# Optimization experiments

Measured on AMD Instinct MI355X. Metric: run time of the kernel, lower is better.

## Reference

```python
import jax, jax.numpy as jnp
from jax import lax
import numpy as np

D_MODEL = 1024
BATCH = 8
SEQ = 4096
DEPTH = 1

GRID_W = 64
CTX_LEN = 256
EPS = 1e-6
ROPE_THETA = 10000.0
V_HEAD_DIM = 128
QK_NOPE_DIM = 128
QK_ROPE_DIM = 64
Q_LORA_RANK = 256
KV_LORA_RANK = 256
MLA_HEADS = D_MODEL // (2 * V_HEAD_DIM)
MLA_WIDTH = MLA_HEADS * V_HEAD_DIM
QK_HEAD_DIM = QK_NOPE_DIM + QK_ROPE_DIM
Q_BLOCK = 128
HGRN_KEY_DIM = 128
HGRN_VAL_DIM = 128
HGRN_HEADS = D_MODEL // (2 * HGRN_VAL_DIM)
HGRN_WIDTH = HGRN_HEADS * HGRN_KEY_DIM
CHUNK = 64
MIX_WIDTH = MLA_WIDTH + HGRN_HEADS * HGRN_VAL_DIM
IN_SIZES = (Q_LORA_RANK, KV_LORA_RANK, QK_ROPE_DIM,
            HGRN_WIDTH, HGRN_WIDTH, HGRN_WIDTH, HGRN_WIDTH, HGRN_WIDTH)
IN_COLS = sum(IN_SIZES)
D_FF = -(-8 * D_MODEL // (3 * 256)) * 256


def rmsnorm(x, g):
    x32 = x.astype(jnp.float32)
    y = x32 * lax.rsqrt(jnp.mean(x32 * x32, axis=-1, keepdims=True) + EPS)
    return (y * g.astype(jnp.float32)).astype(x.dtype)


def modulate(h, shift, scale):
    return h * (1.0 + scale) + shift


def axial_rope_2d(n):
    rows = n // GRID_W
    row = jnp.broadcast_to(jnp.arange(rows)[:, None], (rows, GRID_W)).reshape(n)
    col = jnp.broadcast_to(jnp.arange(GRID_W)[None, :], (rows, GRID_W)).reshape(n)
    axis_dim = QK_ROPE_DIM // 2
    inv = 1.0 / (ROPE_THETA ** (jnp.arange(0, axis_dim, 2, dtype=jnp.float32) / axis_dim))
    ang = jnp.concatenate([row.astype(jnp.float32)[:, None] * inv,
                           col.astype(jnp.float32)[:, None] * inv], axis=-1)
    return jnp.cos(ang), jnp.sin(ang)


def apply_rope(x, cos, sin):
    if x.ndim == 4:
        cos, sin = cos[:, None, :], sin[:, None, :]
    nf = QK_ROPE_DIM // 4
    x32 = x.astype(jnp.float32)
    outs = []
    for a in range(2):
        xa = x32[..., a * 2 * nf:(a + 1) * 2 * nf]
        c, s = cos[..., a * nf:(a + 1) * nf], sin[..., a * nf:(a + 1) * nf]
        x1, x2 = xa[..., :nf], xa[..., nf:]
        outs.append(jnp.concatenate([x1 * c - x2 * s, x2 * c + x1 * s], axis=-1))
    return jnp.concatenate(outs, axis=-1).astype(x.dtype)


def attend_blocks(q, k, v):
    B, N, H, dq = q.shape
    nb = N // Q_BLOCK
    scale = 1.0 / float(np.sqrt(dq))
    qb = jnp.moveaxis(q.reshape(B, nb, Q_BLOCK, H, dq), 1, 0)

    def one(qblk):
        s = jnp.einsum('bqhd,bkhd->bhqk', qblk, k).astype(jnp.float32) * scale
        p = jax.nn.softmax(s, axis=-1).astype(v.dtype)
        return jnp.einsum('bhqk,bkhd->bqhd', p, v)

    o = lax.map(one, qb)
    return jnp.moveaxis(o, 0, 1).reshape(B, N, H, v.shape[-1])


def gla_chunked(q, k, v, log_f, s0):
    B, T, H, dk = q.shape
    dv = v.shape[-1]
    nc = T // CHUNK

    def to_chunks(t):
        return jnp.moveaxis(t.reshape(B, nc, CHUNK, H, t.shape[-1]), 1, 0)

    mask = jnp.tril(jnp.ones((CHUNK, CHUNK), dtype=bool))

    def step(S, inp):
        qc, kc, vc, gc = inp
        b = jnp.cumsum(gc, axis=1)
        b_ref = b[:, CHUNK // 2 - 1][:, None]
        b_last = b[:, -1]
        o_inter = jnp.einsum('bchk,bhkv->bchv', qc * jnp.exp(b), S)
        A = jnp.einsum('bthk,bshk->bhts', qc * jnp.exp(b - b_ref), kc * jnp.exp(b_ref - b))
        A = jnp.where(mask, A, 0.0)
        o_intra = jnp.einsum('bhts,bshv->bthv', A, vc)
        S_new = jnp.exp(b_last)[..., None] * S + jnp.einsum(
            'bshk,bshv->bhkv', kc * jnp.exp(b_last[:, None] - b), vc)
        return S_new, o_inter + o_intra

    s_fin, o = lax.scan(step, s0, (to_chunks(q), to_chunks(k), to_chunks(v), to_chunks(log_f)))
    return s_fin, jnp.moveaxis(o, 0, 1).reshape(B, T, H, dv)


def scan_direction(q, k, v, log_f, s0, reverse):
    if reverse:
        q, k, v, log_f = (jnp.flip(t, axis=1) for t in (q, k, v, log_f))
    s_fin, o = gla_chunked(q, k, v, log_f, s0)
    if reverse:
        o = jnp.flip(o, axis=1)
    return s_fin, o


def token_mixer(h_lat, h_ctx, cos, sin, layer, w_in, g_qn, w_uq, g_kvn, w_ukv,
                lb_fwd, lb_bwd, g_on, w_out, with_ctx_out):
    B, N, _ = h_lat.shape
    L = h_ctx.shape[1]
    offs = [int(v) for v in np.cumsum(IN_SIZES)[:-1]]
    cq_l, ckv_l, kpe_l, hq_l, hi_l, hg_l, ff_l, fb_l = jnp.split(h_lat @ w_in, offs, axis=-1)
    cq_c, ckv_c, kpe_c, hq_c, hi_c, hg_c, ff_c, fb_c = jnp.split(h_ctx @ w_in, offs, axis=-1)

    def mla_q(cq, n):
        q = (rmsnorm(cq, g_qn) @ w_uq).reshape(B, n, MLA_HEADS, QK_HEAD_DIM)
        return q[..., :QK_NOPE_DIM], q[..., QK_NOPE_DIM:]

    def mla_kv(ckv, n):
        kv = (rmsnorm(ckv, g_kvn) @ w_ukv).reshape(B, n, MLA_HEADS, QK_NOPE_DIM + V_HEAD_DIM)
        return kv[..., :QK_NOPE_DIM], kv[..., QK_NOPE_DIM:]

    def full_k(k_nope, k_pe, n):
        k_pe = jnp.broadcast_to(k_pe[:, :, None, :], (B, n, MLA_HEADS, QK_ROPE_DIM))
        return jnp.concatenate([k_nope, k_pe], axis=-1)

    qn_l, qr_l = mla_q(cq_l, N)
    q_lat = jnp.concatenate([qn_l, apply_rope(qr_l, cos, sin)], axis=-1)
    kn_l, v_l = mla_kv(ckv_l, N)
    k_lat = full_k(kn_l, apply_rope(kpe_l, cos, sin), N)
    kn_c, v_c = mla_kv(ckv_c, L)
    k_ctx = full_k(kn_c, kpe_c, L)
    K = jnp.concatenate([k_ctx, k_lat], axis=1)
    V = jnp.concatenate([v_c, v_l], axis=1)
    o_mla_lat = attend_blocks(q_lat, K, V).reshape(B, N, MLA_WIDTH)

    def heads(t, n):
        return t.astype(jnp.float32).reshape(B, n, HGRN_HEADS, HGRN_KEY_DIM)

    def gates(fraw, lb_tab, n):
        lb = jnp.cumsum(jax.nn.softmax(lb_tab.astype(jnp.float32), axis=0), axis=0)[layer]
        f = lb + (1.0 - lb) * jax.nn.sigmoid(fraw.astype(jnp.float32))
        return heads(1.0 - f, n), heads(jnp.log(f), n)

    s0 = jnp.zeros((B, HGRN_HEADS, HGRN_KEY_DIM, HGRN_VAL_DIM), jnp.float32)
    q_hl, v_hl = heads(hq_l, N), heads(hi_l, N)
    q_hc, v_hc = heads(hq_c, L), heads(hi_c, L)
    o_h_lat = 0.0
    o_h_ctx = 0.0
    for fr_l, fr_c, lb_tab, rev in ((ff_l, ff_c, lb_fwd, False), (fb_l, fb_c, lb_bwd, True)):
        k_c, lf_c = gates(fr_c, lb_tab, L)
        s_ctx, o_c = scan_direction(q_hc, k_c, v_hc, lf_c, s0, rev)
        k_l, lf_l = gates(fr_l, lb_tab, N)
        _, o_l = scan_direction(q_hl, k_l, v_hl, lf_l, s_ctx, rev)
        o_h_lat = o_h_lat + o_l
        o_h_ctx = o_h_ctx + o_c

    def hgrn_out(o, hg, n):
        o = rmsnorm(o, g_on).astype(hg.dtype).reshape(B, n, HGRN_HEADS * HGRN_VAL_DIM)
        return o * jax.nn.silu(hg)

    lat_out = jnp.concatenate([o_mla_lat, hgrn_out(o_h_lat, hg_l, N)], axis=-1) @ w_out
    if not with_ctx_out:
        return lat_out, None
    qn_c, qr_c = mla_q(cq_c, L)
    q_ctx = jnp.concatenate([qn_c, qr_c], axis=-1)
    o_mla_ctx = attend_blocks(q_ctx, k_ctx, v_c).reshape(B, L, MLA_WIDTH)
    ctx_out = jnp.concatenate([o_mla_ctx, hgrn_out(o_h_ctx, hg_c, L)], axis=-1) @ w_out
    return lat_out, ctx_out


def swiglu(h, w_gate, w_up, w_down):
    return (jax.nn.silu(h @ w_gate) * (h @ w_up)) @ w_down


def setup_inputs(seed: int = 0) -> dict:
    key = jax.random.key(seed)
    ks = jax.random.split(key, 24)

    def nrm(k, shape, scale):
        return jax.random.normal(k, shape, jnp.float32) * scale

    def gain(k, shape):
        return 1.0 + nrm(k, shape, 0.05)

    return {
        "x": nrm(ks[0], (BATCH, SEQ, D_MODEL), 1.0),
        "c": nrm(ks[1], (BATCH, D_MODEL), 1.0),
        "ctx": nrm(ks[2], (BATCH, CTX_LEN, D_MODEL), 1.0),
        "c_ctx": nrm(ks[3], (D_MODEL,), 1.0),
        "w_mod": nrm(ks[4], (DEPTH, D_MODEL, 6 * D_MODEL), 0.5 * D_MODEL ** -0.5),
        "b_mod": nrm(ks[5], (DEPTH, 6 * D_MODEL), 0.02),
        "g_norm_mix": gain(ks[6], (DEPTH, D_MODEL)),
        "g_norm_ffn": gain(ks[7], (DEPTH, D_MODEL)),
        "w_in": nrm(ks[8], (DEPTH, D_MODEL, IN_COLS), D_MODEL ** -0.5),
        "g_q_norm": gain(ks[9], (DEPTH, Q_LORA_RANK)),
        "w_uq": nrm(ks[10], (DEPTH, Q_LORA_RANK, MLA_HEADS * QK_HEAD_DIM), Q_LORA_RANK ** -0.5),
        "g_kv_norm": gain(ks[11], (DEPTH, KV_LORA_RANK)),
        "w_ukv": nrm(ks[12], (DEPTH, KV_LORA_RANK, MLA_HEADS * (QK_NOPE_DIM + V_HEAD_DIM)), KV_LORA_RANK ** -0.5),
        "lb_fwd": nrm(ks[13], (DEPTH + 1, HGRN_WIDTH), 0.1),
        "lb_bwd": nrm(ks[14], (DEPTH + 1, HGRN_WIDTH), 0.1),
        "g_hgrn_norm": gain(ks[15], (DEPTH, HGRN_VAL_DIM)),
        "w_out": nrm(ks[16], (DEPTH, MIX_WIDTH, D_MODEL), MIX_WIDTH ** -0.5),
        "w_gate": nrm(ks[17], (DEPTH, D_MODEL, D_FF), D_MODEL ** -0.5),
        "w_up": nrm(ks[18], (DEPTH, D_MODEL, D_FF), D_MODEL ** -0.5),
        "w_down": nrm(ks[19], (DEPTH, D_FF, D_MODEL), D_FF ** -0.5),
        "g_final": gain(ks[20], (D_MODEL,)),
    }


def reference(x, c, ctx, c_ctx, w_mod, b_mod, g_norm_mix, g_norm_ffn, w_in, g_q_norm, w_uq,
              g_kv_norm, w_ukv, lb_fwd, lb_bwd, g_hgrn_norm, w_out, w_gate, w_up, w_down, g_final):
    N = x.shape[1]
    cos, sin = axial_rope_2d(N)
    for layer in range(DEPTH):
        mod = jax.nn.silu(c) @ w_mod[layer] + b_mod[layer]
        sh1, sc1, gt1, sh2, sc2, gt2 = jnp.split(mod[:, None, :], 6, axis=-1)
        mod_c = jax.nn.silu(c_ctx) @ w_mod[layer] + b_mod[layer]
        csh1, csc1, cgt1, csh2, csc2, cgt2 = jnp.split(mod_c, 6, axis=-1)
        update_ctx = layer < DEPTH - 1

        h = modulate(rmsnorm(x, g_norm_mix[layer]), sh1, sc1)
        hc = modulate(rmsnorm(ctx, g_norm_mix[layer]), csh1, csc1)
        mix_lat, mix_ctx = token_mixer(h, hc, cos, sin, layer, w_in[layer], g_q_norm[layer],
                                       w_uq[layer], g_kv_norm[layer], w_ukv[layer],
                                       lb_fwd, lb_bwd, g_hgrn_norm[layer], w_out[layer], update_ctx)
        x = x + gt1 * mix_lat
        h2 = modulate(rmsnorm(x, g_norm_ffn[layer]), sh2, sc2)
        x = x + gt2 * swiglu(h2, w_gate[layer], w_up[layer], w_down[layer])
        if update_ctx:
            ctx = ctx + cgt1 * mix_ctx
            hc2 = modulate(rmsnorm(ctx, g_norm_ffn[layer]), csh2, csc2)
            ctx = ctx + cgt2 * swiglu(hc2, w_gate[layer], w_up[layer], w_down[layer])
    return rmsnorm(x, g_final)
```

## Files before the change

### kernel.hip

```cpp
#include <hip/hip_runtime.h>
#include <hip/hip_cooperative_groups.h>
#include <hip/hip_bf16.h>
#include <cstdio>
#include <cstdint>
namespace cg = cooperative_groups;
namespace pg8 {
#define PG8_LAS __attribute__((address_space(3)))
typedef unsigned short bf16_t;
typedef short bf16x8 __attribute__((ext_vector_type(8)));
typedef float f32x4 __attribute__((ext_vector_type(4)));
typedef unsigned u32x4 __attribute__((ext_vector_type(4)));
constexpr int BM = 256, BK = 64, HALF = 128, HTB = HALF * BK * 2  , STAGE_BYTES = 8 * HTB, NXCD = 8, WGM = 8;

__host__ __device__ __forceinline__ int lds_byte(int r, int c) { const int st = (r >> 4) * 2 + (c >> 5), rr = r & 15, cc = c & 31, ob = rr * 64 + cc * 2; return st * 1024 + (ob ^ (((ob >> 9) & 1) << 5)); }
__host__ __device__ __forceinline__ void stage_rc(int b, int& R, int& C) { const int st = b / 1024, sb = b % 1024, swz = sb ^ (((sb >> 9) & 1) << 5); R = (st >> 1) * 16 + swz / 64; C = (st & 1) * 32 + (swz % 64) / 2; }
__host__ __device__ __forceinline__ int perm32(int rho) { const int n = rho >> 4, i = rho & 15; return 8 * (i >> 2) + 4 * n + (i & 3); }

struct Unit { int pm, pn; };
struct Gemm { const bf16_t* A; const bf16_t* Bt; int M, N, K; };

struct StaticOrder {
    int nM, nN, nwg, G, c;
    __host__ __device__ void init(int M, int N, int G_, int c_) { nM = M / BM; nN = N / BM; nwg = nM * nN; G = G_; c = c_; }
    __host__ __device__ bool next(int i, Unit& u) const {
// ... 65 lines not shown
        const char* nA = has_next ? (const char*)g.A + (size_t)nxt.pm * tstep : cA; const char* nB = has_next ? (const char*)g.Bt + (size_t)nxt.pn * tstep : cB;
#pragma unroll 1
        for (int t = 0; t < nt; t += 2) {
            const bool last = (t == nt - 2);
            const char* a1 = cA + (size_t)(t + 1) * kstep;
            const char* a2 = last ? nA : cA + (size_t)(t + 2) * kstep; const char* b2 = last ? nB : cB + (size_t)(t + 2) * kstep;
            const char* a3 = a2 + kstep; const char* b3 = b2 + kstep;
            if (last && has_next) S.a_ready(nxt);
            if constexpr (SP2) {
            PG8_LDB(B0, 0, 0); PG8_LDB(B1, 0, 1); PG8_SCHED; PG8_LDA(At, 0, 0); PG8_STAGE(PG8_SA(1, 1), a1 + hstep, voffA);
            PG8_WAIT_V(8); PG8_WAIT_L(0); PG8_BAR; PG8_MMA(0, 0, At, B0); PG8_MMA(0, 1, At, B1); PG8_BAR; PG8_SCHED;
            PG8_LDA(At, 0, 1); PG8_STAGE(PG8_SB(0, 0), b2, voffB); PG8_STAGE(PG8_SB(0, 1), b2 + hstep, voffB); PG8_STAGE(PG8_SA(0, 0), a2, voffA);
            PG8_WAIT_V(8); PG8_WAIT_L(0); PG8_BAR; PG8_MMA(1, 0, At, B0); PG8_MMA(1, 1, At, B1); PG8_BAR; PG8_SCHED;
            PG8_LDB(B0, 1, 0); PG8_LDB(B1, 1, 1); PG8_SCHED; PG8_LDA(At, 1, 0); PG8_STAGE(PG8_SA(0, 1), a2 + hstep, voffA);
            PG8_WAIT_V(8); PG8_WAIT_L(0); PG8_BAR; PG8_MMA(0, 0, At, B0); PG8_MMA(0, 1, At, B1); PG8_BAR; PG8_SCHED;
            PG8_LDA(At, 1, 1); PG8_STAGE(PG8_SB(1, 0), b3, voffB); PG8_STAGE(PG8_SB(1, 1), b3 + hstep, voffB); PG8_STAGE(PG8_SA(1, 0), a3, voffA);
            PG8_WAIT_V(8); PG8_WAIT_L(0); PG8_BAR; PG8_MMA(1, 0, At, B0); PG8_MMA(1, 1, At, B1); PG8_BAR; PG8_SCHED;
            } else {
            PG8_LDB(B0, 0, 0); PG8_SCHED; PG8_LDA(At, 0, 0); PG8_STAGE(PG8_SA(1, 1), a1 + hstep, voffA);
            PG8_WAIT_L(8); PG8_BAR; PG8_WAIT_L(0); PG8_MMA(0, 0, At, B0); PG8_BAR; PG8_SCHED;
            PG8_LDB(B1, 0, 1); PG8_STAGE(PG8_SB(0, 0), b2, voffB);
            PG8_BAR; PG8_WAIT_L(0); PG8_MMA(0, 1, At, B1); PG8_BAR;
            PG8_LDA(At, 0, 1); PG8_STAGE(PG8_SA(0, 0), a2, voffA);
            PG8_BAR; PG8_WAIT_L(0); PG8_MMA(1, 0, At, B0); PG8_BAR; PG8_SCHED;
            PG8_STAGE(PG8_SB(0, 1), b2 + hstep, voffB);
            PG8_WAIT_V(6); PG8_BAR; PG8_MMA(1, 1, At, B1); PG8_BAR;
            PG8_LDB(B0, 1, 0); PG8_SCHED; PG8_LDA(At, 1, 0); PG8_STAGE(PG8_SA(0, 1), a2 + hstep, voffA);
            PG8_WAIT_L(8); PG8_BAR; PG8_WAIT_L(0); PG8_MMA(0, 0, At, B0); PG8_BAR; PG8_SCHED;
            PG8_LDB(B1, 1, 1); PG8_STAGE(PG8_SB(1, 0), b3, voffB);
            PG8_BAR; PG8_WAIT_L(0); PG8_MMA(0, 1, At, B1); PG8_BAR;
            PG8_LDA(At, 1, 1); PG8_STAGE(PG8_SA(1, 0), a3, voffA);
            PG8_BAR; PG8_WAIT_L(0); PG8_MMA(1, 0, At, B0); PG8_BAR; PG8_SCHED;
            PG8_STAGE(PG8_SB(1, 1), b3 + hstep, voffB);
            PG8_WAIT_V(6); PG8_BAR; PG8_MMA(1, 1, At, B1); PG8_BAR;
            }
        }
        if constexpr (ALIGN_EPI) { if (wr == 0) PG8_BAR; }
        if constexpr (!Epi::AFTER_DRAIN) { E(acc, cur, wr, wc, fr, fq); S.done(cur); }
        if (!has_next) break;
#pragma unroll
        for (int a = 0; a < 2; ++a)
#pragma unroll
            for (int b = 0; b < 2; ++b)
#pragma unroll
                for (int m = 0; m < 4; ++m)
#pragma unroll
                    for (int n = 0; n < 2; ++n) acc[a][b][m][n] = (f32x4){0.f, 0.f, 0.f, 0.f};
        cur = nxt; cA = nA; cB = nB; ++ui;
        if constexpr (ALIGN_EPI) { if (wr == 1) PG8_BAR; }
    }
    PG8_WAIT_V(0);
    if constexpr (!ALIGN_EPI) { if (wr == 0) PG8_BAR; }
    PG8_BAR;
    if constexpr (Epi::AFTER_DRAIN) { E.fused(acc, cur, wr, wc, fr, fq, lds, wid, lane); S.done(cur); }
#undef PG8_SA
#undef PG8_SB
#undef PG8_STAGE
#undef PG8_LDA
#undef PG8_LDB
#undef PG8_MMA
#undef PG8_WAIT_V
#undef PG8_WAIT_L
#undef PG8_BAR
#undef PG8_SCHED
}
}

#define LAS __attribute__((address_space(3)))
typedef unsigned short bf16_t;
typedef short bf16x8 __attribute__((ext_vector_type(8)));
typedef short s16x4 __attribute__((ext_vector_type(4)));
typedef float f32x4 __attribute__((ext_vector_type(4)));
typedef float f32x16 __attribute__((ext_vector_type(16)));
typedef unsigned u32x4 __attribute__((ext_vector_type(4)));
typedef unsigned u32x2 __attribute__((ext_vector_type(2)));

constexpr int NB = 8, SEQ = 4096, DM = 1024, CTXL = 256;
constexpr int ML = NB * SEQ, MC = NB * CTXL, MT = ML + MC;
constexpr int NIN = 3136, NINP = 3328, DFF = 2816, KVL = CTXL + SEQ;
constexpr int NCH = 68;
constexpr float EPS = 1e-6f;
constexpr size_t MiB = 1u << 20;
constexpr size_t WS_MOD = 0, WS_LBF = 256 * 1024, WS_LBB = 258 * 1024, WS_RCOS = 260 * 1024, WS_RSIN = 264 * 1024, WS_ROWSS = 512 * 1024;
constexpr size_t WS_WIN = 1 * MiB, WS_WUQ = 8 * MiB, WS_WUKV = 8 * MiB + 512 * 1024, WS_WOUT = 9 * MiB, WS_WGU = 11 * MiB, WS_WDN = 22 * MiB, WS_DG = 28 * MiB;
constexpr size_t WS_A = 32 * MiB;
constexpr size_t WS_CQ = 169 * MiB, WS_CKV = 186 * MiB, WS_HQ = 203 * MiB, WS_HI = 237 * MiB, WS_HG = 271 * MiB, WS_GF = 305 * MiB, WS_GB = 339 * MiB;
constexpr size_t WS_V = 373 * MiB, WS_MIX = 407 * MiB, WS_ACT = 169 * MiB, WS_RSSP = 471 * MiB, WS_BAR = 480 * MiB, WS_END = 481 * MiB;
constexpr int LDS_BYTES = 147456;

__device__ __forceinline__ unsigned f2bf(float f) { unsigned u = __builtin_bit_cast(unsigned, f); return (u + 0x7fffu + ((u >> 16) & 1u)) >> 16; }
__device__ __forceinline__ float bf2f(unsigned h) { return __builtin_bit_cast(float, h << 16); }
typedef __bf16 bf16v2_t __attribute__((ext_vector_type(2)));
__device__ __forceinline__ unsigned pk2(float lo, float hi) { bf16v2_t v; v.x = (__bf16)lo; v.y = (__bf16)hi; return __builtin_bit_cast(unsigned, v); }
__device__ __forceinline__ float wave_sum(float v) {
#pragma unroll
    for (int o = 1; o < 64; o <<= 1) v += __shfl_xor(v, o);
    return v;
}
__device__ __forceinline__ float sigmoidf_(float x) { return 1.f / (1.f + __expf(-x)); }
#define LDS_WAIT() asm volatile("s_waitcnt lgkmcnt(0)" ::: "memory")

struct Args {
    const float *x, *c, *ctx, *c_ctx, *w_mod, *b_mod, *g_mix, *g_ffn, *w_in, *g_qn, *w_uq, *g_kvn, *w_ukv, *lb_fwd, *lb_bwd, *g_on, *w_out, *w_gate, *w_up, *w_down, *g_final;
    float* out; unsigned char* ws; int ph_lo, ph_hi;
};

__device__ __forceinline__ void p0_mod_item(const Args& a, char* ldsc, int item) {
    float* sl = (float*)ldsc;
    float* red = sl + 9216;
    const int tid = threadIdx.x, wave = tid >> 6, lane = tid & 63;
    for (int i = tid; i < 9216; i += 512) { const float v = (i < 8192) ? a.c[i] : a.c_ctx[i - 8192]; sl[i] = v * sigmoidf_(v); }
    __syncthreads();
    float acc[9];
#pragma unroll
    for (int r = 0; r < 9; ++r) acc[r] = 0.f;
    const float* wp = a.w_mod + (size_t)(wave * 128) * 6144 + item * 64 + lane;
#pragma unroll 4
    for (int k = 0; k < 128; ++k) {
        const float w = wp[(size_t)k * 6144];
#pragma unroll
        for (int r = 0; r < 9; ++r) acc[r] += sl[r * 1024 + wave * 128 + k] * w;
    }
#pragma unroll
    for (int r = 0; r < 9; ++r) red[(wave * 9 + r) * 64 + lane] = acc[r];
    __syncthreads();
    float* MOD = (float*)(a.ws + WS_MOD);
    for (int i = tid; i < 576; i += 512) {
        const int r = i >> 6, l = i & 63; float s = 0.f;
#pragma unroll
        for (int w = 0; w < 8; ++w) s += red[(w * 9 + r) * 64 + l];
        MOD[r * 6144 + item * 64 + l] = s + a.b_mod[item * 64 + l];
    }
    __syncthreads();
}
__device__ __forceinline__ void p0_transpose_item(const float* W, int N, bf16_t* WT, int Kd, int drow0, const float* kscale, float* scr, int k0, int n0, int lane) {
#pragma unroll 8
    for (int i = 0; i < 32; ++i) { const int kk = 2 * i + (lane >> 5); float v = W[(size_t)(k0 + kk) * N + n0 + (lane & 31)]; if (kscale) v *= kscale[k0 + kk]; scr[kk * 33 + (lane & 31)] = v; }
    LDS_WAIT(); asm volatile("" ::: "memory");
    const int c = lane & 7;
#pragma unroll
    for (int j = 0; j < 4; ++j) { const int n = (lane >> 3) + 8 * j; const float* s = scr + (8 * c) * 33 + n;
        u32x4 o; o.x = pk2(s[0 * 33], s[1 * 33]); o.y = pk2(s[2 * 33], s[3 * 33]); o.z = pk2(s[4 * 33], s[5 * 33]); o.w = pk2(s[6 * 33], s[7 * 33]);
        *(u32x4*)(WT + (size_t)(drow0 + n) * Kd + k0 + 8 * c) = o; }
    LDS_WAIT(); asm volatile("" ::: "memory");
}
__device__ __forceinline__ void p0_prologue(const Args& a, char* ldsc, int G) {
    const int tid = threadIdx.x, wave = tid >> 6, lane = tid & 63;
    unsigned char* ws = a.ws;
    if (blockIdx.x < 96) p0_mod_item(a, ldsc, blockIdx.x);
    if ((int)blockIdx.x == G - 1) {
        float* LBF = (float*)(ws + WS_LBF); float* LBB = (float*)(ws + WS_LBB);
        LBF[tid] = 1.f / (1.f + __expf(a.lb_fwd[512 + tid] - a.lb_fwd[tid]));
        LBB[tid] = 1.f / (1.f + __expf(a.lb_bwd[512 + tid] - a.lb_bwd[tid]));
        float* RC = (float*)(ws + WS_RCOS); float* RS = (float*)(ws + WS_RSIN);
        for (int i = tid; i < 1024; i += 512) {
            const int pos = i >> 4, fi = i & 15;
            const float inv = exp2f(-(float)fi * (13.287712379549449f / 16.f));
            const float ang = (float)pos * inv;
            const float kq = rintf(ang * 0.15915494309189535f);
            float r = fmaf(-kq, 6.28125f, ang); r = fmaf(-kq, 0.0019353071795864769f, r);
            RC[i] = __cosf(r); RS[i] = __sinf(r);
        }
    }
    { u32x4* pz = (u32x4*)(ws + WS_WIN + (size_t)NIN * 1024 * 2); const u32x4 z = {0u, 0u, 0u, 0u};
      for (int i = blockIdx.x * 512 + tid; i < (NINP - NIN) * 1024 * 2 / 16; i += G * 512) pz[i] = z; }
    float* scr = (float*)(ldsc + wave * 16384);
    const int gw = blockIdx.x * 8 + wave, NGW = G * 8;
    constexpr int I_IN = 16 * 98, I_UQ = 4 * 24, I_UKV = 4 * 32, I_OUT = 16 * 32, I_G = 16 * 88, I_DN = 44 * 32;
    constexpr int NITEMS = I_IN + I_UQ + I_UKV + I_OUT + 2 * I_G + I_DN;
    for (int it = gw; it < NITEMS; it += NGW) {
        int r = it;
        if (r < I_IN) { const int kb = r / 98, nb = r % 98; p0_transpose_item(a.w_in, NIN, (bf16_t*)(ws + WS_WIN), 1024, 32 * nb, nullptr, scr, 64 * kb, 32 * nb, lane); continue; } r -= I_IN;
        if (r < I_UQ) { const int kb = r / 24, nb = r % 24; p0_transpose_item(a.w_uq, 768, (bf16_t*)(ws + WS_WUQ), 256, 32 * nb, a.g_qn, scr, 64 * kb, 32 * nb, lane); continue; } r -= I_UQ;
        if (r < I_UKV) { const int kb = r / 32, nb = r % 32; p0_transpose_item(a.w_ukv, 1024, (bf16_t*)(ws + WS_WUKV), 256, 32 * nb, a.g_kvn, scr, 64 * kb, 32 * nb, lane); continue; } r -= I_UKV;
        if (r < I_OUT) { const int kb = r / 32, nb = r % 32; p0_transpose_item(a.w_out, 1024, (bf16_t*)(ws + WS_WOUT), 1024, 32 * nb, nullptr, scr, 64 * kb, 32 * nb, lane); continue; } r -= I_OUT;
        if (r < 2 * I_G) { const int up = r >= I_G; if (up) r -= I_G; const int kb = r / 88, nb = r % 88, n0 = 32 * nb;
            const int drow = (n0 >> 7) * 256 + (n0 & 127) + (up ? 128 : 0);
            p0_transpose_item(up ? a.w_up : a.w_gate, DFF, (bf16_t*)(ws + WS_WGU), 1024, drow, nullptr, scr, 64 * kb, n0, lane); continue; } r -= 2 * I_G;
        { const int kb = r / 32, nb = r % 32; p0_transpose_item(a.w_down, 1024, (bf16_t*)(ws + WS_WDN), DFF, 32 * nb, nullptr, scr, 64 * kb, 32 * nb, lane); }
    }
}

template <int NR>
__device__ __forceinline__ void rows_norm_mod_bf16(const float* const (&src)[NR], const float* g, const float* const (&md)[NR], int shoff, bf16_t* const (&dst)[NR], const bool (&ok)[NR], int lane) {
    f32x4 v[NR][4]; float s[NR];
#pragma unroll
    for (int i = 0; i < NR; ++i) { s[i] = 0.f; if (ok[i]) {
#pragma unroll
        for (int j = 0; j < 4; ++j) v[i][j] = ((const f32x4*)src[i])[lane + 64 * j]; } }
#pragma unroll
    for (int i = 0; i < NR; ++i) if (ok[i]) {
#pragma unroll
        for (int j = 0; j < 4; ++j) s[i] += (v[i][j].x * v[i][j].x + v[i][j].y * v[i][j].y) + (v[i][j].z * v[i][j].z + v[i][j].w * v[i][j].w); }
#pragma unroll
    for (int o = 1; o < 64; o <<= 1) {
#pragma unroll
        for (int i = 0; i < NR; ++i) s[i] += __shfl_xor(s[i], o); }
#pragma unroll
    for (int i = 0; i < NR; ++i) if (ok[i]) {
        const float rstd = rsqrtf(s[i] * (1.f / 1024.f) + EPS);
        u32x2* o8 = (u32x2*)dst[i] + lane;
#pragma unroll
        for (int j = 0; j < 4; ++j) {
            const f32x4 gg = ((const f32x4*)g)[lane + 64 * j], s1 = ((const f32x4*)(md[i] + shoff + 1024))[lane + 64 * j], s0 = ((const f32x4*)(md[i] + shoff))[lane + 64 * j];
            const f32x4 y = v[i][j] * rstd * gg * (s1 + 1.f) + s0;
            u32x2 w; w.x = pk2(y.x, y.y); w.y = pk2(y.z, y.w); o8[64 * j] = w;
        }
    }
}
template <int NR>
__device__ __forceinline__ void rows_norm_mod_pre(const float* const (&src)[NR], const f32x4 (&A)[4], const f32x4 (&B)[4], bf16_t* const (&dst)[NR], int lane) {
    f32x4 v[NR][4]; float s[NR];
#pragma unroll
    for (int i = 0; i < NR; ++i) { s[i] = 0.f;
#pragma unroll
        for (int j = 0; j < 4; ++j) v[i][j] = ((const f32x4*)src[i])[lane + 64 * j]; }
#pragma unroll
    for (int i = 0; i < NR; ++i) {
#pragma unroll
// ... 81 lines not shown
                        if (fq == 0) RSS[((size_t)row * 2 + (cbase < 256 ? 0 : 1)) * 8 + bj * 4 + wc] = ss;
                    } else if (cbase < 576) {
                        const int axis = (cbase - 512) >> 5;
                        const bool lat = row < ML;
                        const int n = row & 4095;
                        const int pos = axis ? (n & 63) : (n >> 6);
                        rope8(v, fq, RC, RS, lat ? pos : 0, lat);
                        const int b = lat ? (row >> 12) : ((row - ML) >> 8);
                        const int kvpos = lat ? (CTXL + n) : ((row - ML) & 255);
                        const u32x4 w = pack8(v);
#pragma unroll
                        for (int h = 0; h < 4; ++h) *(u32x4*)(Kb + ((size_t)(b * 4 + h) * KVL + kvpos) * 192 + 128 + axis * 32 + 8 * fq) = w;
                    } else if (cbase < 2112) {
                        const int seg = (cbase - 576) >> 9;
                        bf16_t* base = (bf16_t*)(ws + WS_HQ + (size_t)seg * (WS_HI - WS_HQ));
                        *(u32x4*)(base + (size_t)row * 512 + (c0 - 576 - seg * 512)) = pack8(v);
                    } else {
                        const int dirn = (cbase - 2112) >> 9, j = c0 - 2112 - dirn * 512;
                        const float* lbp = (const float*)(ws + WS_LBF + (size_t)dirn * (WS_LBB - WS_LBF)) + j;
                        typedef _Float16 h8 __attribute__((ext_vector_type(8)));
                        h8 o;
#pragma unroll
                        for (int e = 0; e < 8; ++e) { const float lb = lbp[e]; const float f = lb + (1.f - lb) * sigmoidf_(v[e]); o[e] = (_Float16)__logf(f); }
                        *(h8*)((_Float16*)(ws + WS_GF + (size_t)dirn * (WS_GB - WS_GF)) + (size_t)row * 512 + j) = o;
                    }
                }
        }
    }
};
struct EpiQ {
    static constexpr bool PERM = true, AFTER_DRAIN = false;
    bf16_t* Q; const float* RSS; const float *RC, *RS;
    __device__ __forceinline__ void operator()(const pg8::f32x4 (&acc)[2][2][4][2], const pg8::Unit& u, int wr, int wc, int fr, int fq) const {
#pragma unroll
        for (int bj = 0; bj < 2; ++bj) {
            const int cbase = u.pn * 256 + bj * 128 + wc * 32;
            const int h = cbase / 192, d0 = cbase - h * 192;
            const bool rope = d0 >= 128; const int axis = (d0 - 128) >> 5;
#pragma unroll
            for (int ai = 0; ai < 2; ++ai)
#pragma unroll
                for (int m = 0; m < 4; ++m) {
                    const int row = u.pm * 256 + ai * 128 + wr * 64 + m * 16 + fr;
                    const f32x4 s0 = *(const f32x4*)(RSS + (size_t)row * 16), s1 = *(const f32x4*)(RSS + (size_t)row * 16 + 4);
                    const float rstd = rsqrtf((((s0.x + s0.y) + (s0.z + s0.w)) + ((s1.x + s1.y) + (s1.z + s1.w))) * (1.f / 256.f) + EPS);
                    float v[8];
#pragma unroll
                    for (int e = 0; e < 4; ++e) { v[e] = acc[ai][bj][m][0][e] * rstd; v[4 + e] = acc[ai][bj][m][1][e] * rstd; }
                    const int b = row >> 12, n = row & 4095;
                    if (rope) { const int pos = axis ? (n & 63) : (n >> 6); rope8(v, fq, RC, RS, pos, true); }
                    *(u32x4*)(Q + ((size_t)(b * 4 + h) * SEQ + n) * 192 + d0 + 8 * fq) = pack8(v);
                    asm volatile("" ::: "memory");
                }
        }
    }
};
struct EpiKV {
    static constexpr bool PERM = true, AFTER_DRAIN = false;
    bf16_t *Kb, *Vb; const float* RSS;
    __device__ __forceinline__ void operator()(const pg8::f32x4 (&acc)[2][2][4][2], const pg8::Unit& u, int wr, int wc, int fr, int fq) const {
#pragma unroll
        for (int bj = 0; bj < 2; ++bj) {
            const int cbase = u.pn * 256 + bj * 128 + wc * 32;
            const int h = cbase >> 8, j0 = cbase & 255;
#pragma unroll
            for (int ai = 0; ai < 2; ++ai)
#pragma unroll
                for (int m = 0; m < 4; ++m) {
                    const int row = u.pm * 256 + ai * 128 + wr * 64 + m * 16 + fr;
                    const f32x4 s0 = *(const f32x4*)(RSS + (size_t)row * 16 + 8), s1 = *(const f32x4*)(RSS + (size_t)row * 16 + 12);
                    const float rstd = rsqrtf((((s0.x + s0.y) + (s0.z + s0.w)) + ((s1.x + s1.y) + (s1.z + s1.w))) * (1.f / 256.f) + EPS);
                    float v[8];
#pragma unroll
                    for (int e = 0; e < 4; ++e) { v[e] = acc[ai][bj][m][0][e] * rstd; v[4 + e] = acc[ai][bj][m][1][e] * rstd; }
                    const bool lat = row < ML;
                    const int b = lat ? (row >> 12) : ((row - ML) >> 8);
                    const int kvpos = lat ? (CTXL + (row & 4095)) : ((row - ML) & 255);
                    const size_t r = (size_t)(b * 4 + h) * KVL + kvpos;
                    if (j0 < 128) *(u32x4*)(Kb + r * 192 + j0 + 8 * fq) = pack8(v);
                    else          *(u32x4*)(Vb + r * 128 + (j0 - 128) + 8 * fq) = pack8(v);
                    asm volatile("" ::: "memory");
                }
        }
    }
};
struct EpiRes {
    static constexpr bool PERM = false, AFTER_DRAIN = false;
    const float* base; float* out; const float* gate;
    __device__ __forceinline__ void operator()(const pg8::f32x4 (&acc)[2][2][4][2], const pg8::Unit& u, int wr, int wc, int fr, int fq) const {
#pragma unroll
        for (int ai = 0; ai < 2; ++ai)
#pragma unroll
            for (int m = 0; m < 4; ++m) {
                const int row = u.pm * 256 + ai * 128 + wr * 64 + m * 16 + fr;
                const float* gp = gate + (size_t)(row >> 12) * 6144;
#pragma unroll
                for (int bj = 0; bj < 2; ++bj)
#pragma unroll
                    for (int n = 0; n < 2; ++n) {
                        const int c = u.pn * 256 + bj * 128 + wc * 32 + 16 * n + 4 * fq;
                        const f32x4 g = *(const f32x4*)(gp + c), bs = *(const f32x4*)(base + (size_t)row * 1024 + c);
                        const pg8::f32x4 a4 = acc[ai][bj][m][n];
                        f32x4 o; o.x = bs.x + g.x * a4[0]; o.y = bs.y + g.y * a4[1]; o.z = bs.z + g.z * a4[2]; o.w = bs.w + g.w * a4[3];
                        *(f32x4*)(out + (size_t)row * 1024 + c) = o;
                    }
            }
    }
};
struct EpiSwiglu {
    static constexpr bool PERM = true, AFTER_DRAIN = false;
    bf16_t* ACT;
    __device__ __forceinline__ void operator()(const pg8::f32x4 (&acc)[2][2][4][2], const pg8::Unit& u, int wr, int wc, int fr, int fq) const {
#pragma unroll
        for (int ai = 0; ai < 2; ++ai)
#pragma unroll
            for (int m = 0; m < 4; ++m) {
                const int row = u.pm * 256 + ai * 128 + wr * 64 + m * 16 + fr;
                float v[8];
#pragma unroll
                for (int n = 0; n < 2; ++n)
#pragma unroll
                    for (int e = 0; e < 4; ++e) { const float g = acc[ai][0][m][n][e], uu = acc[ai][1][m][n][e]; v[4 * n + e] = g * sigmoidf_(g) * uu; }
                *(u32x4*)(ACT + (size_t)row * DFF + u.pn * 128 + wc * 32 + 8 * fq) = pack8(v);
            }
    }
};

#ifndef ATT_QREG
#define ATT_QREG 2
#endif
namespace att {
constexpr int NW = 8, QBLK = 32, KVBLK = 64;
constexpr float SCALE = 0.07216878364870322f;
constexpr float THR = 8.f;
constexpr int LDQ = 192, LDK = 192, LDV = 128, LDO = 1024;
constexpr int SHM_V = KVBLK * 128 * 2, SHM_K = KVBLK * 512, SHM_ATTN = 2 * SHM_V + 2 * SHM_K;
static_assert(SHM_ATTN <= 163840, "attention LDS");
#define KSWZ(row, colB) ((row) * 512 + ((colB) ^ (((((row) & 7) | ((((row) >> 4) & 1) << 3))) << 4)))
#define SBAR() __builtin_amdgcn_sched_barrier(0)
__device__ __forceinline__ int crow(int r, int hi) { return (r & 3) + 8 * (r >> 2) + 4 * hi; }
__device__ __forceinline__ unsigned cvtpk(float lo, float hi) { return pk2(lo, hi); }
__device__ __forceinline__ void partialSM(f32x16& p0, f32x16& p1, float& m_reg, float& mn, float& alpha) {
  constexpr float C = SCALE * 1.4426950408889634f;
  float pmax = p0[0];
#pragma unroll
  for (int r = 1; r < 16; ++r) pmax = fmaxf(pmax, p0[r]);
#pragma unroll
  for (int r = 0; r < 16; ++r) pmax = fmaxf(pmax, p1[r]);
  { auto rr = __builtin_amdgcn_permlane32_swap(__float_as_uint(pmax), __float_as_uint(pmax), false, false);
    pmax = fmaxf(__uint_as_float(rr[0]), __uint_as_float(rr[1])); }
  if (__builtin_expect(__all(pmax - m_reg <= THR / SCALE), 1)) { mn = m_reg; alpha = 1.f; }
  else { mn = fmaxf(m_reg, pmax); alpha = __builtin_amdgcn_exp2f((m_reg - mn) * C); m_reg = mn; }
  float mnC = -mn * C;
#pragma unroll
  for (int r = 0; r < 16; ++r) p0[r] = fmaf(p0[r], C, mnC);
#pragma unroll
  for (int r = 0; r < 16; ++r) p1[r] = fmaf(p1[r], C, mnC);
#pragma unroll
  for (int r = 0; r < 16; ++r) p0[r] = __builtin_amdgcn_exp2f(p0[r]);
}
__device__ __forceinline__ void finishSM(f32x16& p0, f32x16& p1, float alpha, float& l_reg, bf16x8& pa0, bf16x8& pa1, bf16x8& pa2, bf16x8& pa3) {
#pragma unroll
  for (int r = 0; r < 16; ++r) p1[r] = __builtin_amdgcn_exp2f(p1[r]);
  float ps = 0;
#pragma unroll
  for (int r = 0; r < 16; ++r) ps += p0[r];
// ... 374 lines not shown
            const unsigned tg = og / nx;
            if (og + 1u == (tg + 1u) * nx) xb_add(&bar[XB_TOPGEN], 1u);
            else XB_SPIN(xb_ld(&bar[XB_TOPGEN]) == tg, bar);
            __builtin_amdgcn_fence(__ATOMIC_ACQUIRE, "agent");
            xb_add(&bar[XB_XGEN(b.x)], 1u);
            asm volatile("s_waitcnt vmcnt(0)" ::: "memory");
        } else {
            XB_SPIN(xb_ld(&bar[XB_XGEN(b.x)]) == gen, bar);
            __builtin_amdgcn_fence(__ATOMIC_ACQUIRE, "agent");
            asm volatile("s_waitcnt vmcnt(0)" ::: "memory");
        }
    }
    __syncthreads();
}

__global__ void __launch_bounds__(512, 2) fwd_megakernel(Args a) {
    extern __shared__ __attribute__((aligned(16))) unsigned char lds[];
    cg::grid_group grid = cg::this_grid();
    const int tid = threadIdx.x, wave = __builtin_amdgcn_readfirstlane(tid >> 6), lane = tid & 63;
    const int G = gridDim.x;
    unsigned char* ws = a.ws;
    LAS unsigned char* ldsl = (LAS unsigned char*)lds;
    char* ldsc = (char*)lds;
    const int lo = a.ph_lo, hi = a.ph_hi;
#ifndef SKIPMASK
#define SKIPMASK 0
#endif
#ifndef REPMASK
#define REPMASK 0
#endif
#define REPN(k) (((REPMASK >> (k)) & 1) ? 2 : 1)
#define IN(k) (!((SKIPMASK >> (k)) & 1) && lo <= (k) && (k) < hi)
#define SEAM(k) do { if (lo <= (k) && (k) + 1 < hi) { xcd_barrier(xbar); } } while (0)
    volatile LAS unsigned* xst = (volatile LAS unsigned*)(ldsl + LDS_BYTES - 16);
    if (tid < 4) xst[tid] = 0u;
    __syncthreads();
    XcdBarrier xbar; xbar.bar = (unsigned*)(ws + WS_BAR); xbar.x = 0; xbar.st = xst;
    if (hi - lo > 1) xbar = xcd_barrier_post((unsigned*)(ws + WS_BAR), xst);
    if (lo < 0) grid.sync();
    float* MOD = (float*)(ws + WS_MOD);
    float* RSS = (float*)(ws + WS_RSSP);
    const float* RC = (const float*)(ws + WS_RCOS); const float* RS = (const float*)(ws + WS_RSIN);
    bf16_t* Hb = (bf16_t*)(ws + WS_A);
    bf16_t* Qb = (bf16_t*)a.out;
    bf16_t* Kb = (bf16_t*)((char*)a.out + 48 * MiB);
    bf16_t* Vb = (bf16_t*)(ws + WS_V);
    bf16_t* MIX = (bf16_t*)(ws + WS_MIX);
    const int gw = blockIdx.x * 8 + wave, NGW = G * 8;

    if (IN(0)) { p0_prologue(a, ldsc, G); }
    SEAM(0);
    if (IN(1)) {
        if (G == 256) {
            f32x4 A[4], B[4]; const int bb = gw >> 8, rw = gw & 255;
            load_mod_params(a.g_mix, MOD + (size_t)bb * 6144, 0, A, B, lane);
#pragma unroll 1
            for (int it = 0; it < 4; ++it) { const float* src[4]; bf16_t* dst[4];
#pragma unroll
                for (int i = 0; i < 4; ++i) { const int r = bb * 4096 + rw + 256 * (4 * it + i); src[i] = a.x + (size_t)r * 1024; dst[i] = Hb + (size_t)r * 1024; }
                rows_norm_mod_pre<4>(src, A, B, dst, lane); }
            load_mod_params(a.g_mix, MOD + (size_t)8 * 6144, 0, A, B, lane);
            { const float* src[1] = {a.ctx + (size_t)gw * 1024}; bf16_t* dst[1] = {Hb + (size_t)(ML + gw) * 1024}; rows_norm_mod_pre<1>(src, A, B, dst, lane); }
        } else
        for (int r0 = gw; r0 < MT; r0 += 4 * NGW) {
            const float* src[4]; const float* md[4]; bf16_t* dst[4]; bool ok[4];
#pragma unroll
            for (int i = 0; i < 4; ++i) { const int r = r0 + i * NGW; ok[i] = r < MT; const int rr = ok[i] ? r : r0; const bool lat = rr < ML;
                src[i] = lat ? a.x + (size_t)rr * 1024 : a.ctx + (size_t)(rr - ML) * 1024; md[i] = MOD + (size_t)(lat ? (rr >> 12) : 8) * 6144; dst[i] = Hb + (size_t)rr * 1024; }
            rows_norm_mod_bf16<4>(src, a.g_mix, md, 0, dst, ok, lane);
        }
    }
#ifdef ZERO_MIX
    if (IN(1)) { u32x4* mz = (u32x4*)(ws + WS_MIX); const u32x4 z = {0u, 0u, 0u, 0u}; for (size_t i = (size_t)blockIdx.x * 512 + tid; i < (size_t)ML * 1024 * 2 / 16; i += (size_t)G * 512) mz[i] = z; }
#endif
    SEAM(1);
    if (IN(2)) {
        pg8::Gemm g{Hb, (const bf16_t*)(ws + WS_WIN), MT, NINP, 1024}; pg8::StaticOrder S; S.init(MT, NINP, G, (int)blockIdx.x);
        EpiInProj E{ws, Kb};
        pg8::gemm_phase<EpiInProj, pg8::StaticOrder, true, true>(ldsl, g, S, E);
    }
    SEAM(2);
    if (IN(3)) {
#ifndef SKIP3A
        { pg8::Gemm g{(const bf16_t*)(ws + WS_CQ), (const bf16_t*)(ws + WS_WUQ), ML, 768, 256}; pg8::StaticOrder S; S.init(ML, 768, G, (int)blockIdx.x);
          EpiQ E{Qb, RSS, RC, RS};
          pg8::gemm_phase<EpiQ, pg8::StaticOrder, true, true>(ldsl, g, S, E); }
#endif
#ifndef SKIP3B
        { pg8::Gemm g{(const bf16_t*)(ws + WS_CKV), (const bf16_t*)(ws + WS_WUKV), MT, 1024, 256}; pg8::StaticOrder S; S.init(MT, 1024, G, (int)blockIdx.x);
          EpiKV E{Kb, Vb, RSS};
          pg8::gemm_phase<EpiKV, pg8::StaticOrder, true, true>(ldsl, g, S, E); }
#endif
#ifndef SKIP3C
        hgrn_passA_loop(a, ldsc, G);
#endif
    }
#ifdef EXPJ
    if (IN(3)) {
        const u32x4* srcA = (const u32x4*)(ws + EXPJ_A); const u32x4* srcB = (const u32x4*)(ws + EXPJ_B); u32x4* dst = (u32x4*)MIX;
        for (size_t i = (size_t)blockIdx.x * 512 + tid; i < (size_t)ML * 64; i += (size_t)G * 512) { const size_t r = i >> 6, c = i & 63; dst[r * 128 + c] = srcA[r * 64 + c]; dst[r * 128 + 64 + c] = srcB[r * 64 + c]; }
    }
#endif
    SEAM(3);
    if (IN(4)) { hgrn_passB(a, G); }
    SEAM(4);
    if (IN(5)) {
#ifndef SKIP5A
        for (int u = blockIdx.x; u < 512; u += G) {
            int bh, qb;
            if (G == 256) { const int xcd = blockIdx.x & 7, cu = blockIdx.x >> 3, i = u >> 8; bh = xcd * 4 + i * 2 + (cu >> 4); qb = cu & 15; }
            else { bh = u >> 4; qb = u & 15; }
            const int b = bh >> 2, h = bh & 3;
            att::attn_body(Qb + ((size_t)bh * SEQ + qb * 256) * 192, Kb + (size_t)bh * KVL * 192, Vb + (size_t)bh * KVL * 128,
                           MIX + ((size_t)b * SEQ + qb * 256) * 1024 + h * 128, KVL, ldsc);
        }
#endif
#ifndef SKIP5B
        for (int it = blockIdx.x; it < 2048; it += G) hgrn_passC(a, ldsc, it);
#endif
    }
#ifdef EXPM
    if (IN(5)) { const u32x4* src = (const u32x4*)(ws + WS_A); u32x4* dst = (u32x4*)MIX;
        for (size_t i = (size_t)blockIdx.x * 512 + tid; i < (size_t)ML * 128; i += (size_t)G * 512) dst[i] = src[i]; }
#endif
    SEAM(5);
    if (IN(6)) {
        pg8::Gemm g{MIX, (const bf16_t*)(ws + WS_WOUT), ML, 1024, 1024}; pg8::StaticOrder S; S.init(ML, 1024, G, (int)blockIdx.x);
        EpiRes E{a.x, a.out, MOD + 2048};
        pg8::gemm_phase<EpiRes, pg8::StaticOrder, true, true>(ldsl, g, S, E);
    }
    SEAM(6);
    if (IN(7)) {
        if (G == 256) {
            f32x4 A[4], B[4]; const int bb = gw >> 8, rw = gw & 255;
            load_mod_params(a.g_ffn, MOD + (size_t)bb * 6144, 3072, A, B, lane);
#pragma unroll 1
            for (int it = 0; it < 4; ++it) { const float* src[4]; bf16_t* dst[4];
#pragma unroll
                for (int i = 0; i < 4; ++i) { const int r = bb * 4096 + rw + 256 * (4 * it + i); src[i] = a.out + (size_t)r * 1024; dst[i] = Hb + (size_t)r * 1024; }
                rows_norm_mod_pre<4>(src, A, B, dst, lane); }
        } else
        for (int r0 = gw; r0 < ML; r0 += 4 * NGW) {
            const float* src[4]; const float* md[4]; bf16_t* dst[4]; bool ok[4];
#pragma unroll
            for (int i = 0; i < 4; ++i) { const int r = r0 + i * NGW; ok[i] = r < ML; const int rr = ok[i] ? r : r0;
                src[i] = a.out + (size_t)rr * 1024; md[i] = MOD + (size_t)(rr >> 12) * 6144; dst[i] = Hb + (size_t)rr * 1024; }
            rows_norm_mod_bf16<4>(src, a.g_ffn, md, 3072, dst, ok, lane);
        }
    }
    SEAM(7);
    if (IN(8)) {
        pg8::Gemm g{Hb, (const bf16_t*)(ws + WS_WGU), ML, 2 * DFF, 1024}; pg8::StaticOrder S; S.init(ML, 2 * DFF, G, (int)blockIdx.x);
        EpiSwiglu E{(bf16_t*)(ws + WS_ACT)};
        pg8::gemm_phase<EpiSwiglu, pg8::StaticOrder, true, true>(ldsl, g, S, E);
    }
    SEAM(8);
    if (IN(9)) {
        pg8::Gemm g{(const bf16_t*)(ws + WS_ACT), (const bf16_t*)(ws + WS_WDN), ML, 1024, DFF}; pg8::StaticOrder S; S.init(ML, 1024, G, (int)blockIdx.x);
        EpiRes E{a.out, a.out, MOD + 5120};
        pg8::gemm_phase<EpiRes, pg8::StaticOrder, true, true>(ldsl, g, S, E);
    }
    SEAM(9);
    if (IN(10)) {
        if (ML % (4 * NGW) == 0) { for (int r0 = gw; r0 < ML; r0 += 4 * NGW) { float* rows[4];
#pragma unroll
            for (int i = 0; i < 4; ++i) rows[i] = a.out + (size_t)(r0 + i * NGW) * 1024;
            rows_norm_f32<4>(rows, a.g_final, lane); } }
        else { for (int r = gw; r < ML; r += NGW) { float* rows[1] = {a.out + (size_t)r * 1024}; rows_norm_f32<1>(rows, a.g_final, lane); } }
    }
#ifdef EXTRA_SYNCS
    if (hi - lo > 5) { for (int i_ = 0; i_ < EXTRA_SYNCS; ++i_) grid.sync(); }
#endif
#ifdef PROBE_PHASE
    if (a.ph_lo == 11) {
// ... 56 lines not shown
```

Baseline: 1.735 ms.

## Merge Q and KV up-projection GEMMs into one combined tile schedule

```diff
diff --git a/kernel.hip b/kernel.hip
--- a/kernel.hip
+++ b/kernel.hip
@@ -171,7 +171,7 @@
 constexpr float EPS = 1e-6f;
 constexpr size_t MiB = 1u << 20;
 constexpr size_t WS_MOD = 0, WS_LBF = 256 * 1024, WS_LBB = 258 * 1024, WS_RCOS = 260 * 1024, WS_RSIN = 264 * 1024, WS_ROWSS = 512 * 1024;
-constexpr size_t WS_WIN = 1 * MiB, WS_WUQ = 8 * MiB, WS_WUKV = 8 * MiB + 512 * 1024, WS_WOUT = 9 * MiB, WS_WGU = 11 * MiB, WS_WDN = 22 * MiB, WS_DG = 28 * MiB;
+constexpr size_t WS_WIN = 1 * MiB, WS_WUQ = 8 * MiB, WS_WUKV = 8 * MiB + 768 * 256 * 2, WS_WOUT = 9 * MiB, WS_WGU = 11 * MiB, WS_WDN = 22 * MiB, WS_DG = 28 * MiB;
 constexpr size_t WS_A = 32 * MiB;
 constexpr size_t WS_CQ = 169 * MiB, WS_CKV = 186 * MiB, WS_HQ = 203 * MiB, WS_HI = 237 * MiB, WS_HG = 271 * MiB, WS_GF = 305 * MiB, WS_GB = 339 * MiB;
 constexpr size_t WS_V = 373 * MiB, WS_MIX = 407 * MiB, WS_ACT = 169 * MiB, WS_RSSP = 471 * MiB, WS_BAR = 480 * MiB, WS_END = 481 * MiB;
@@ -204,7 +204,7 @@
 #pragma unroll
     for (int r = 0; r < 9; ++r) acc[r] = 0.f;
     const float* wp = a.w_mod + (size_t)(wave * 128) * 6144 + item * 64 + lane;
-#pragma unroll 4
+#pragma unroll 16
     for (int k = 0; k < 128; ++k) {
         const float w = wp[(size_t)k * 6144];
 #pragma unroll
@@ -223,7 +223,7 @@
     __syncthreads();
 }
 __device__ __forceinline__ void p0_transpose_item(const float* W, int N, bf16_t* WT, int Kd, int drow0, const float* kscale, float* scr, int k0, int n0, int lane) {
-#pragma unroll 8
+#pragma unroll 16
     for (int i = 0; i < 32; ++i) { const int kk = 2 * i + (lane >> 5); float v = W[(size_t)(k0 + kk) * N + n0 + (lane & 31)]; if (kscale) v *= kscale[k0 + kk]; scr[kk * 33 + (lane & 31)] = v; }
     LDS_WAIT(); asm volatile("" ::: "memory");
     const int c = lane & 7;
@@ -471,6 +471,25 @@
                     asm volatile("" ::: "memory");
                 }
         }
+    }
+};
+struct QKVOrder {
+    int G, c;
+    __device__ bool next(int i, pg8::Unit& u) const {
+        const int L = i * G + c;
+        if (L >= 384 + 544) return false;
+        if (L < 384) { u.pm = L / 3; u.pn = L % 3; } else { const int l2 = L - 384; u.pm = 136 + (l2 >> 2); u.pn = 3 + (l2 & 3); }
+        return true;
+    }
+    __device__ __forceinline__ void a_ready(const pg8::Unit&) const {}
+    __device__ __forceinline__ void done(const pg8::Unit&) const {}
+};
+struct EpiQKV {
+    static constexpr bool PERM = true, AFTER_DRAIN = false;
+    EpiQ q; EpiKV kv;
+    __device__ __forceinline__ void operator()(const pg8::f32x4 (&acc)[2][2][4][2], const pg8::Unit& u, int wr, int wc, int fr, int fq) const {
+        if (u.pn < 3) q(acc, u, wr, wc, fr, fq);
+        else { const pg8::Unit v{u.pm - 136, u.pn - 3}; kv(acc, v, wr, wc, fr, fq); }
     }
 };
 struct EpiRes {
@@ -1011,14 +1030,9 @@
     SEAM(2);
     if (IN(3)) {
 #ifndef SKIP3A
-        { pg8::Gemm g{(const bf16_t*)(ws + WS_CQ), (const bf16_t*)(ws + WS_WUQ), ML, 768, 256}; pg8::StaticOrder S; S.init(ML, 768, G, (int)blockIdx.x);
-          EpiQ E{Qb, RSS, RC, RS};
-          pg8::gemm_phase<EpiQ, pg8::StaticOrder, true, true>(ldsl, g, S, E); }
-#endif
-#ifndef SKIP3B
-        { pg8::Gemm g{(const bf16_t*)(ws + WS_CKV), (const bf16_t*)(ws + WS_WUKV), MT, 1024, 256}; pg8::StaticOrder S; S.init(MT, 1024, G, (int)blockIdx.x);
-          EpiKV E{Kb, Vb, RSS};
-          pg8::gemm_phase<EpiKV, pg8::StaticOrder, true, true>(ldsl, g, S, E); }
+        { pg8::Gemm g{(const bf16_t*)(ws + WS_CQ), (const bf16_t*)(ws + WS_WUQ), 2 * MT, 768 + 1024, 256}; QKVOrder S{G, (int)blockIdx.x};
+          EpiQKV E{EpiQ{Qb, RSS, RC, RS}, EpiKV{Kb, Vb, RSS}};
+          pg8::gemm_phase<EpiQKV, QKVOrder, true, true>(ldsl, g, S, E); }
 #endif
 #ifndef SKIP3C
         hgrn_passA_loop(a, ldsc, G);
```

After: 1.727 ms. No clear change (-0.5%).
